# Kernel optimization log

Hardware: AMD Instinct MI355X
Metric: run time of the kernel (lower is better)

The kernel has to match this reference:

```python
import jax
import jax.numpy as jnp
from jax import lax

D_MODEL = 2048
BATCH = 2
SEQ = 8192
DEPTH = 2

GRID_W = 64
CTX_LEN = 256
HEAD_DIM = 128
ROPE_BASE = 10000.0
EPS = 1e-6
Q_BLOCK = 128
NEG = -1e30

A_HEADS = 8
A_KV_HEADS = 2
B_HEADS = 8
B_Q_RANK = 512
B_KV_RANK = 512
B_NOPE = 128
B_ROPE = 64
B_V = 128
C_HEADS = 8
C_KV_HEADS = 2
C_WINDOW = 128
D_HEADS = 8
NA_KH = 8
NA_KW = 16

A_IN = (A_HEADS + 2 * A_KV_HEADS) * HEAD_DIM
B_IN = B_Q_RANK + B_KV_RANK + B_ROPE
AB_IN = A_IN + B_IN
AB_MIX = A_HEADS * HEAD_DIM + B_HEADS * B_V
C_IN = (C_HEADS + 2 * C_KV_HEADS) * HEAD_DIM
D_IN = 3 * D_HEADS * HEAD_DIM
CD_IN = C_IN + D_IN
CD_MIX = (C_HEADS + D_HEADS) * HEAD_DIM
D_FF = -(-8 * D_MODEL // (3 * 256)) * 256
N_AB = (DEPTH + 1) // 2
N_CD = DEPTH // 2


def rmsnorm(x, g):
    xf = x.astype(jnp.float32)
    xf = xf * lax.rsqrt(jnp.mean(xf * xf, axis=-1, keepdims=True) + EPS)
    return (xf * g.astype(jnp.float32)).astype(x.dtype)


def modulate(n, shift, scale):
    return n * (1 + scale) + shift


def swiglu(u, wg, wu, wd):
    return (jax.nn.silu(u @ wg) * (u @ wu)) @ wd


def rope_2d(n_tok, dim, dtype):
    t = jnp.arange(n_tok, dtype=jnp.int32)
    row = (t // GRID_W).astype(jnp.float32)
    col = (t % GRID_W).astype(jnp.float32)
    half = dim // 2
    inv_freq = ROPE_BASE ** (-jnp.arange(0, half, 2, dtype=jnp.float32) / half)
    ar = row[:, None] * inv_freq[None, :]
    ac = col[:, None] * inv_freq[None, :]
    ang = jnp.concatenate([ar, ar, ac, ac], axis=-1)
    return jnp.cos(ang).astype(dtype), jnp.sin(ang).astype(dtype)


def apply_rope(x, cos, sin):
    x1, x2, x3, x4 = jnp.split(x, 4, axis=-1)
    rot = jnp.concatenate([-x2, x1, -x4, x3], axis=-1)
    return x * cos[:, None, :] + rot * sin[:, None, :]


def softmax_attend(q, k, v, scale):
    s = jnp.einsum('bqgrd,bkgd->bgrqk', q, k, preferred_element_type=jnp.float32) * scale
    p = jax.nn.softmax(s, axis=-1).astype(v.dtype)
    return jnp.einsum('bgrqk,bkgd->bqgrd', p, v)


def dense_blocked(q, k, v, scale):
    B, L = q.shape[:2]
    nb = L // Q_BLOCK
    qb = jnp.moveaxis(q.reshape((B, nb, Q_BLOCK) + q.shape[2:]), 1, 0)
    ob = lax.map(lambda qi: softmax_attend(qi, k, v, scale), qb)
    return jnp.moveaxis(ob, 0, 1).reshape((B, L) + ob.shape[3:])


def qkv_heads(p, n_q, n_kv, qn, kn):
    B, L = p.shape[:2]
    q, k, v = jnp.split(p, [n_q * HEAD_DIM, (n_q + n_kv) * HEAD_DIM], axis=-1)
    q = rmsnorm(q.reshape(B, L, n_q, HEAD_DIM), qn)
    k = rmsnorm(k.reshape(B, L, n_kv, HEAD_DIM), kn)
    return q, k, v.reshape(B, L, n_kv, HEAD_DIM)


def mixer_a(p_lat, p_ctx, qn, kn, cos, sin, need_ctx):
    B, L = p_lat.shape[:2]
    n_ctx = p_ctx.shape[1]
    R = A_HEADS // A_KV_HEADS
    scale = HEAD_DIM ** -0.5
    qc, kc, vc = qkv_heads(p_ctx, A_HEADS, A_KV_HEADS, qn, kn)
    ql, kl, vl = qkv_heads(p_lat, A_HEADS, A_KV_HEADS, qn, kn)
    ql = apply_rope(ql, cos, sin)
    kl = apply_rope(kl, cos, sin)
    k_all = jnp.concatenate([kc, kl], axis=1)
    v_all = jnp.concatenate([vc, vl], axis=1)
    o_lat = dense_blocked(ql.reshape(B, L, A_KV_HEADS, R, HEAD_DIM), k_all, v_all, scale).reshape(B, L, A_HEADS * HEAD_DIM)
    o_ctx = None
    if need_ctx:
        o_ctx = softmax_attend(qc.reshape(B, n_ctx, A_KV_HEADS, R, HEAD_DIM), kc, vc, scale).reshape(B, n_ctx, A_HEADS * HEAD_DIM)
    return o_lat, o_ctx


def mla_heads(p, qa_n, kva_n, w_uq, w_ukv, rope):
    B, L = p.shape[:2]
    cq, ckv, kr = jnp.split(p, [B_Q_RANK, B_Q_RANK + B_KV_RANK], axis=-1)
    q = (rmsnorm(cq, qa_n) @ w_uq).reshape(B, L, B_HEADS, B_NOPE + B_ROPE)
    kv = (rmsnorm(ckv, kva_n) @ w_ukv).reshape(B, L, B_HEADS, B_NOPE + B_V)
    q_nope, q_rope = jnp.split(q, [B_NOPE], axis=-1)
    k_nope, v = jnp.split(kv, [B_NOPE], axis=-1)
    kr = kr[:, :, None, :]
    if rope is not None:
        q_rope = apply_rope(q_rope, rope[0], rope[1])
        kr = apply_rope(kr, rope[0], rope[1])
    q = jnp.concatenate([q_nope, q_rope], axis=-1)[:, :, :, None, :]
    k = jnp.concatenate([k_nope, jnp.broadcast_to(kr, (B, L, B_HEADS, B_ROPE))], axis=-1)
    return q, k, v


def mixer_b(p_lat, p_ctx, qa_n, kva_n, w_uq, w_ukv, cos, sin, need_ctx):
    B, L = p_lat.shape[:2]
    n_ctx = p_ctx.shape[1]
    scale = (B_NOPE + B_ROPE) ** -0.5
    qc, kc, vc = mla_heads(p_ctx, qa_n, kva_n, w_uq, w_ukv, None)
    ql, kl, vl = mla_heads(p_lat, qa_n, kva_n, w_uq, w_ukv, (cos, sin))
    k_all = jnp.concatenate([kc, kl], axis=1)
    v_all = jnp.concatenate([vc, vl], axis=1)
    o_lat = dense_blocked(ql, k_all, v_all, scale).reshape(B, L, B_HEADS * B_V)
    o_ctx = None
    if need_ctx:
        o_ctx = softmax_attend(qc, kc, vc, scale).reshape(B, n_ctx, B_HEADS * B_V)
    return o_lat, o_ctx


def mixer_c(p_lat, p_ctx, qn, kn, sink, cos, sin, need_ctx):
    B, L = p_lat.shape[:2]
    n_ctx = p_ctx.shape[1]
    G, R = C_KV_HEADS, C_HEADS // C_KV_HEADS
    nb = L // Q_BLOCK
    scale = HEAD_DIM ** -0.5
    sink_gr = sink.reshape(G, R).astype(jnp.float32)
    qc, kc, vc = qkv_heads(p_ctx, C_HEADS, C_KV_HEADS, qn, kn)
    ql, kl, vl = qkv_heads(p_lat, C_HEADS, C_KV_HEADS, qn, kn)
    ql = apply_rope(ql, cos, sin)
    kl = apply_rope(kl, cos, sin)
    qb = ql.reshape(B, nb, Q_BLOCK, G, R, HEAD_DIM)

    def band(t):
        tp = jnp.pad(t, ((0, 0), (Q_BLOCK, Q_BLOCK), (0, 0), (0, 0)))
        tb = tp.reshape(B, nb + 2, Q_BLOCK, G, HEAD_DIM)
        return jnp.concatenate([tb[:, :-2], tb[:, 1:-1], tb[:, 2:]], axis=2)

    kb, vb = band(kl), band(vl)
    n_idx = jnp.arange(nb)[:, None, None]
    qpos = n_idx * Q_BLOCK + jnp.arange(Q_BLOCK)[None, :, None]
    kpos = (n_idx - 1) * Q_BLOCK + jnp.arange(3 * Q_BLOCK)[None, None, :]
    valid = (jnp.abs(kpos - qpos) <= C_WINDOW) & (kpos >= 0) & (kpos < L)
    s_win = jnp.einsum('bnqgrd,bnkgd->bngrqk', qb, kb, preferred_element_type=jnp.float32) * scale
    s_win = jnp.where(valid[None, :, None, None], s_win, NEG)
    s_ctx = jnp.einsum('bnqgrd,bkgd->bngrqk', qb, kc, preferred_element_type=jnp.float32) * scale
    s_sink = jnp.broadcast_to(sink_gr[None, None, :, :, None, None], s_ctx.shape[:-1] + (1,))
    p = jax.nn.softmax(jnp.concatenate([s_ctx, s_win, s_sink], axis=-1), axis=-1).astype(vb.dtype)
    o = (jnp.einsum('bngrqk,bkgd->bnqgrd', p[..., :n_ctx], vc)
         + jnp.einsum('bngrqk,bnkgd->bnqgrd', p[..., n_ctx:n_ctx + 3 * Q_BLOCK], vb))
    o_lat = o.reshape(B, L, C_HEADS * HEAD_DIM)
    o_ctx = None
    if need_ctx:
        qcg = qc.reshape(B, n_ctx, G, R, HEAD_DIM)
        s = jnp.einsum('bqgrd,bkgd->bgrqk', qcg, kc, preferred_element_type=jnp.float32) * scale
        s_sink_c = jnp.broadcast_to(sink_gr[None, :, :, None, None], s.shape[:-1] + (1,))
        pc = jax.nn.softmax(jnp.concatenate([s, s_sink_c], axis=-1), axis=-1)[..., :n_ctx].astype(vc.dtype)
        o_ctx = jnp.einsum('bgrqk,bkgd->bqgrd', pc, vc).reshape(B, n_ctx, C_HEADS * HEAD_DIM)
    return o_lat, o_ctx


def mixer_d(p_lat, p_ctx, qn, kn, rpb, need_ctx):
    B, L = p_lat.shape[:2]
    n_ctx = p_ctx.shape[1]
    rows = L // GRID_W
    kh = min(NA_KH, rows)
    scale = HEAD_DIM ** -0.5
    qc, kc, vc = qkv_heads(p_ctx, D_HEADS, D_HEADS, qn, kn)
    ql, kl, vl = qkv_heads(p_lat, D_HEADS, D_HEADS, qn, kn)
    grid = (B, rows, GRID_W, D_HEADS, HEAD_DIM)
    qg, kg, vg = ql.reshape(grid), kl.reshape(grid), vl.reshape(grid)
    cols = jnp.arange(GRID_W)
    col_start = jnp.clip(cols - NA_KW // 2, 0, GRID_W - NA_KW)
    col_idx = col_start[:, None] + jnp.arange(NA_KW)[None, :]
    bias_cols = rpb[:, :, col_idx - cols[:, None] + NA_KW - 1].astype(jnp.float32)

    def row_block(args):
        qr, r = args
        rs = jnp.clip(r - kh // 2, 0, rows - kh)
        kq = lax.dynamic_slice_in_dim(kg, rs, kh, axis=1)[:, :, col_idx]
        vq = lax.dynamic_slice_in_dim(vg, rs, kh, axis=1)[:, :, col_idx]
        s_nb = jnp.einsum('bchd,bicjhd->bhcij', qr, kq, preferred_element_type=jnp.float32) * scale
        di = rs + jnp.arange(kh) - r
        s_nb = s_nb + jnp.transpose(bias_cols[:, di + NA_KH - 1], (0, 2, 1, 3))[None]
        s_ctx = jnp.einsum('bchd,bkhd->bhck', qr, kc, preferred_element_type=jnp.float32) * scale
        s = jnp.concatenate([s_ctx, s_nb.reshape(B, D_HEADS, GRID_W, kh * NA_KW)], axis=-1)
        p = jax.nn.softmax(s, axis=-1).astype(vq.dtype)
        p_nb = p[..., n_ctx:].reshape(B, D_HEADS, GRID_W, kh, NA_KW)
        return (jnp.einsum('bhck,bkhd->bchd', p[..., :n_ctx], vc)
                + jnp.einsum('bhcij,bicjhd->bchd', p_nb, vq))

    o = lax.map(row_block, (jnp.moveaxis(qg, 1, 0), jnp.arange(rows)))
    o_lat = jnp.moveaxis(o, 0, 1).reshape(B, L, D_HEADS * HEAD_DIM)
    o_ctx = None
    if need_ctx:
        o_ctx = softmax_attend(qc[:, :, :, None, :], kc, vc, scale).reshape(B, n_ctx, D_HEADS * HEAD_DIM)
    return o_lat, o_ctx


def setup_inputs(seed: int = 0) -> dict:
    key = jax.random.key(seed)
    ks = iter(jax.random.split(key, 32))
    f32 = jnp.float32

    def nrm(shape, s=1.0):
        return jax.random.normal(next(ks), shape, f32) * s

    def gain(shape):
        return 1.0 + nrm(shape, 0.02)

    D = D_MODEL
    return {
        'x': nrm((BATCH, SEQ, D)),
        'c': nrm((BATCH, D)),
        'ctx': nrm((BATCH, CTX_LEN, D)),
        'c_ctx': nrm((D,)),
        'w_mod': nrm((DEPTH, D, 6 * D), D ** -0.5),
        'b_mod': nrm((DEPTH, 6 * D), 0.02),
        'g_mix_pre': gain((DEPTH, D)),
        'g_mix_post': gain((DEPTH, D)),
        'g_ffn_pre': gain((DEPTH, D)),
# ... rest of the reference not shown
```

## Files before the change

### kernel.hip

```cpp
#include <hip/hip_runtime.h>
#include <hip/hip_cooperative_groups.h>
#include <cstdio>
#include <cstdint>
namespace cg = cooperative_groups;
__device__ __forceinline__ int fresh_tid(int wave0) { int l; asm volatile("v_mbcnt_lo_u32_b32 %0, -1, 0\n\tv_mbcnt_hi_u32_b32 %0, -1, %0" : "=v"(l)); return wave0 * 64 + l; }
namespace pg8 {
#define PG8_LAS __attribute__((address_space(3)))
typedef unsigned short bf16_t;
typedef short bf16x8 __attribute__((ext_vector_type(8)));
typedef float f32x4 __attribute__((ext_vector_type(4)));
typedef unsigned u32x4 __attribute__((ext_vector_type(4)));
constexpr int BM = 256, BK = 64, HALF = 128, HTB = HALF * BK * 2  , STAGE_BYTES = 8 * HTB, NXCD = 8, WGM = 8;

__host__ __device__ __forceinline__ int lds_byte(int r, int c) { const int st = (r >> 4) * 2 + (c >> 5), rr = r & 15, cc = c & 31, ob = rr * 64 + cc * 2; return st * 1024 + (ob ^ (((ob >> 9) & 1) << 5)); }
__host__ __device__ __forceinline__ void stage_rc(int b, int& R, int& C) { const int st = b / 1024, sb = b % 1024, swz = sb ^ (((sb >> 9) & 1) << 5); R = (st >> 1) * 16 + swz / 64; C = (st & 1) * 32 + (swz % 64) / 2; }
__host__ __device__ __forceinline__ int perm32(int rho) { const int n = rho >> 4, i = rho & 15; return 8 * (i >> 2) + 4 * n + (i & 3); }

struct Unit { int pm, pn; };
struct Gemm { const bf16_t* A; const bf16_t* Bt; int M, N, K, lda, ldb, nNr; };
__host__ __device__ __forceinline__ Gemm mk_gemm(const bf16_t* A, const bf16_t* Bt, int M, int N, int K, int lda) { Gemm g; g.A = A; g.Bt = Bt; g.M = M; g.N = N; g.K = K; g.lda = lda; g.ldb = K; g.nNr = N / BM; return g; }

struct StaticOrder {
    int nM, nN, nwg, G, c;
    __host__ __device__ void init(int M, int N, int G_, int c_) { nM = M / BM; nN = N / BM; nwg = nM * nN; G = G_; c = c_; }
// ... 293 lines not shown
  else {
    if (t < a.nctx) return;
    if constexpr (MODE == 1) {
      const int kb = a.kpos0 + (t - a.nctx) * 64, qw = a.qpos0 + wid * 32;
      if (kb + 63 - qw <= 128 && qw + 31 - kb <= 128) return;
      const int q = qw + r32;
#pragma unroll
      for (int r = 0; r < 16; ++r) { const int d0 = kb + crow(r, hi) - q, d1 = d0 + 32;
        if (d0 > 128 || d0 < -128) p0[r] = -1e30f;
        if (d1 > 128 || d1 < -128) p1[r] = -1e30f; }
    } else {
      const int kr = a.klo + (t - a.nctx), rq = a.r0 + (wid >> 1);
      const int rs = min(max(rq - 4, 0), 120);
      if (kr < rs || kr >= rs + 8) {
#pragma unroll
        for (int r = 0; r < 16; ++r) { p0[r] = -1e30f; p1[r] = -1e30f; }
        return; }
      const int c = (wid & 1) * 32 + r32, cs = min(max(c - 8, 0), 48);
      int cb = 4 * hi - c + 63, vb = 4 * hi - cs;
      asm volatile("" : "+v"(cb), "+v"(vb));
      const float* bp = bias_lds + (kr - rq + 7) * 128 + cb;
#pragma unroll
      for (int r = 0; r < 16; ++r) { const int k0 = (r & 3) + 8 * (r >> 2), k1 = k0 + 32;
        const float b0 = bp[k0], b1 = bp[k1];
        p0[r] = ((unsigned)(k0 + vb) < 16u) ? fmaf(b0, a.inv_scale, p0[r]) : -1e30f;
        p1[r] = ((unsigned)(k1 + vb) < 16u) ? fmaf(b1, a.inv_scale, p1[r]) : -1e30f;
        if ((r & 3) == 3) SBAR(); }
    }
  }
}

template <int DQ, int MODE>
__device__ __forceinline__ void attn_unit(const Args& a, char* lds, const int wave0) {
  constexpr int SHM_K = KVBLK * DQ * 2, NQ = DQ / 16, OFF_K = 3 * SHM_V, OFF_WS = OFF_K + 2 * SHM_K;
  const int tid = fresh_tid(wave0), wid = tid >> 6, lane = tid & 63, r32 = lane & 31, hi = lane >> 5;
  char* V_lds = lds; char* K_lds = lds + OFF_K;
  float* ws = (float*)(lds + OFF_WS) + wid * 64; float* li_l = ws; float* al_l = ws + 32;
  float* bias_l = (float*)(lds + OFF_WS + 2048);
  if constexpr (MODE == 2) { if (tid < 465) bias_l[(tid / 31) * 128 + 48 + (tid % 31)] = a.rpb[tid]; }
  float m_reg = -1e30f, l_reg = 0; f32x16 o[4] = {}; bf16x8 qr[NQ];
  const float C = a.C, thr_raw = a.thr_raw;
  const bf16* Qw = a.Q + (long)(wid * QBLK + r32) * a.ldq + hi * 8;
#pragma unroll
  for (int d0 = 0; d0 < NQ; ++d0) qr[d0] = *reinterpret_cast<const bf16x8*>(Qw + d0 * 16);
  if constexpr (DQ == 128) {
    if (a.qgain) { float xf[8][8]; float ss = 0.f;
#pragma unroll
      for (int d0 = 0; d0 < 8; ++d0)
#pragma unroll
        for (int e = 0; e < 8; ++e) { xf[d0][e] = __uint_as_float(((unsigned)(unsigned short)qr[d0][e]) << 16); ss += xf[d0][e] * xf[d0][e]; }
      { auto rr = __builtin_amdgcn_permlane32_swap(__float_as_uint(ss), __float_as_uint(ss), false, false); ss = __uint_as_float(rr[0]) + __uint_as_float(rr[1]); }
      const float rstd = rsqrtf(ss * (1.0f / 128.0f) + 1e-6f);
#pragma unroll
      for (int d0 = 0; d0 < 8; ++d0) { const float* gp = a.qgain + d0 * 16 + hi * 8;
#pragma unroll
        for (int e = 0; e < 8; ++e) xf[d0][e] = xf[d0][e] * rstd * gp[e]; }
      if (a.qrope_t0 >= 0) { const int t = a.qrope_t0 + wid * QBLK + r32; const float prow = (float)(t >> 6), pcol = (float)(t & 63);
#pragma unroll
        for (int half = 0; half < 2; ++half)
#pragma unroll
          for (int blk = 0; blk < 2; ++blk)
#pragma unroll
            for (int e = 0; e < 8; ++e) { const int j = blk * 16 + hi * 8 + e, da = 4 * half + blk, db = da + 2;
              const float inv_freq = __builtin_amdgcn_exp2f(-(float)j * (13.287712379549449f / 32.0f)); float rev = (half ? pcol : prow) * inv_freq * 0.15915494309189535f; rev -= rintf(rev);
              const float sn = __builtin_amdgcn_sinf(rev), cs = __builtin_amdgcn_cosf(rev);
              const float x = xf[da][e], y = xf[db][e]; xf[da][e] = x * cs - y * sn; xf[db][e] = y * cs + x * sn; } }
#pragma unroll
      for (int d0 = 0; d0 < 8; ++d0) { bf16x8 w;
#pragma unroll
        for (int e = 0; e < 8; ++e) { unsigned u = __float_as_uint(xf[d0][e]); u = (u + 0x7fffu + ((u >> 16) & 1u)) >> 16; w[e] = (short)u; }
        qr[d0] = w; } } }
  if constexpr (DQ == 192) {
    if (a.qrope_t0 >= 0) { const int t = a.qrope_t0 + wid * QBLK + r32; const float prow = (float)(t >> 6), pcol = (float)(t & 63);
#pragma unroll
      for (int half = 0; half < 2; ++half) { bf16x8 xa = qr[8 + 2 * half], xb = qr[9 + 2 * half]; const float pos = half ? pcol : prow;
#pragma unroll
        for (int e = 0; e < 8; ++e) { const int j = hi * 8 + e;
          const float inv_freq = __builtin_amdgcn_exp2f(-(float)j * (13.287712379549449f / 16.0f)); float rev = pos * inv_freq * 0.15915494309189535f; rev -= rintf(rev);
          const float sn = __builtin_amdgcn_sinf(rev), cs = __builtin_amdgcn_cosf(rev);
          const float x = __uint_as_float(((unsigned)(unsigned short)xa[e]) << 16), y = __uint_as_float(((unsigned)(unsigned short)xb[e]) << 16);
          const float nx = x * cs - y * sn, ny = y * cs + x * sn; unsigned ux = __float_as_uint(nx), uy = __float_as_uint(ny);
          ux = (ux + 0x7fffu + ((ux >> 16) & 1u)) >> 16; uy = (uy + 0x7fffu + ((uy >> 16) & 1u)) >> 16; xa[e] = (short)ux; xb[e] = (short)uy; }
        qr[8 + 2 * half] = xa; qr[9 + 2 * half] = xb; } } }
  const int sr = tid >> 4, sc = (tid & 15) * 8, vst0 = v_st(sr, sc), vst1 = v_st(32 + sr, sc);
  const int sr2 = tid >> 3, sc2 = (tid & 7) * 8;
  const int vb0 = (int)(uintptr_t)V_lds + v_rd_base(lane);
  int kx[4];
#pragma unroll
  for (int q = 0; q < 4; ++q) kx[q] = (int)(uintptr_t)K_lds + r32 * (DQ * 2) + ((q * 32 + hi * 16) ^ ((r32 & 7) << 4));
  bf16x8 s_vs0, s_vs1, s_ks0, s_ks1, s_ks2;
  const int vo0 = sr * a.ldv + sc, vo1 = (32 + sr) * a.ldv + sc, ko0 = sr * a.ldk + sc, ko1 = (32 + sr) * a.ldk + sc, ko2 = sr2 * a.ldk2 + sc2;
#define KROW(t) ((t) < a.nctx ? a.ctx_row0 + 64 * (t) : a.lat_row0 + 64 * ((t) - a.nctx))
#define SLOAD(t) do { const long kr_ = KROW(t); const bf16* vp_ = a.V + kr_ * a.ldv; const bf16* kp_ = a.K + kr_ * a.ldk; \
    s_vs0 = *reinterpret_cast<const bf16x8*>(vp_ + vo0); s_vs1 = *reinterpret_cast<const bf16x8*>(vp_ + vo1); \
    s_ks0 = *reinterpret_cast<const bf16x8*>(kp_ + ko0); s_ks1 = *reinterpret_cast<const bf16x8*>(kp_ + ko1); \
    if constexpr (DQ == 192) s_ks2 = *reinterpret_cast<const bf16x8*>(a.K2 + kr_ * a.ldk2 + ko2); } while (0)
#define SWRITE(t) do { char* vd_ = V_lds + ((t) % 3) * SHM_V; char* kd_ = K_lds + ((t) & 1) * SHM_K; \
    *(bf16x8*)(vd_ + vst0) = s_vs0; *(bf16x8*)(vd_ + vst1) = s_vs1; \
    *(bf16x8*)(kd_ + kswz<DQ>(sr, sc * 2)) = s_ks0; *(bf16x8*)(kd_ + kswz<DQ>(32 + sr, sc * 2)) = s_ks1; \
    if constexpr (DQ == 192) *(bf16x8*)(kd_ + kswz<DQ>(sr2, 256 + sc2 * 2)) = s_ks2; } while (0)
#define RESC(al) do { if (__any((al) < 1.f)) { if (hi == 0) al_l[r32] = (al); asm volatile("s_waitcnt lgkmcnt(0)" ::: "memory"); \
    _Pragma("unroll") for (int d = 0; d < 4; ++d) _Pragma("unroll") for (int r = 0; r < 16; ++r) o[d][r] *= al_l[crow(r, hi)]; } } while (0)
  f32x16 pA0, pA1, pB0, pB1; float mnA, mnB, alA, alB; bf16x8 pa0, pa1, pa2, pa3; const int NT = a.NT;
#define STEP(j, PN0, PN1, MNN, ALN, PP0, PP1, ALP) do { const int j_ = (j); \
    __syncthreads(); \
    if (j_ + 1 < NT) SWRITE(j_ + 1); \
    SBAR(); qkt<DQ>(PN0, PN1, kx, (j_ & 1) * SHM_K, qr); maskf<MODE>(PN0, PN1, j_, a, wid, r32, hi, bias_l); \
    finishSM(PP0, PP1, ALP, l_reg, pa0, pa1, pa2, pa3); SBAR(); \
    if (j_ + 2 < NT) SLOAD(j_ + 2); SBAR(); \
    pv_d0(o, vb0 + ((j_ - 1) % 3) * SHM_V, pa0, pa1, pa2, pa3); partialSM(PN0, PN1, m_reg, MNN, ALN, C, thr_raw); \
    RESC(ALN); } while (0)
  SLOAD(0); SWRITE(0); SLOAD(1); SWRITE(1); if (2 < NT) SLOAD(2);
  __syncthreads();
  qkt<DQ>(pA0, pA1, kx, 0, qr); maskf<MODE>(pA0, pA1, 0, a, wid, r32, hi, bias_l); partialSM(pA0, pA1, m_reg, mnA, alA, C, thr_raw);
  for (int j = 1; j + 1 < NT; j += 2) {
    STEP(j, pB0, pB1, mnB, alB, pA0, pA1, alA);
    STEP(j + 1, pA0, pA1, mnA, alA, pB0, pB1, alB);
  }
  STEP(NT - 1, pB0, pB1, mnB, alB, pA0, pA1, alA);
  finishSM(pB0, pB1, alB, l_reg, pa0, pa1, pa2, pa3); SBAR();
  pv_d0(o, vb0 + ((NT - 1) % 3) * SHM_V, pa0, pa1, pa2, pa3);
  if constexpr (MODE == 1) l_reg += __builtin_amdgcn_exp2f(a.sink_l2 - m_reg * C);
  if (hi == 0) li_l[r32] = l_reg; asm volatile("s_waitcnt lgkmcnt(0)" ::: "memory");
  float rli[16];
#pragma unroll
  for (int r = 0; r < 16; ++r) rli[r] = __builtin_amdgcn_rcpf(li_l[crow(r, hi)]);
  bf16* Ow = a.O + (long)(wid * QBLK) * a.ldo;
#pragma unroll
  for (int r = 0; r < 16; ++r) { const int orow = crow(r, hi);
#pragma unroll
    for (int d0 = 0; d0 < 4; ++d0) { const float v = o[d0][r] * rli[r]; unsigned u = __float_as_uint(v); u = (u + 0x7fffu + ((u >> 16) & 1u)) >> 16; Ow[(long)orow * a.ldo + d0 * 32 + r32] = (bf16)u; } }
  __syncthreads();
#undef KROW
#undef SLOAD
#undef SWRITE
#undef RESC
#undef STEP
}
#undef SBAR
}
#define LAS __attribute__((address_space(3)))
typedef unsigned short bf16;
typedef float f32x4 __attribute__((ext_vector_type(4)));
typedef unsigned v4u __attribute__((ext_vector_type(4)));
typedef unsigned v2u __attribute__((ext_vector_type(2)));
constexpr int NWAVES = 8, NTHR = 512;
constexpr int DM = 2048, SEQ = 8192, NCTX = 256, MLAT = 2 * SEQ, MALL = MLAT + 2 * NCTX, DFF = 5632;
constexpr int N_IN0 = 2816, N_IN1 = 4608, N_UQ = 1536, N_UKV = 2048, N_GU = 2 * DFF;
constexpr float EPS = 1e-6f;
constexpr size_t MiB = 1u << 20;
constexpr size_t WS_MOD = 0, WS_BAR = 512 * 1024, BAR_BYTES = 16384;
constexpr size_t WS_WIN0 = 1 * MiB, WS_WUQ = WS_WIN0 + 11 * MiB, WS_WUKV = WS_WUQ + 2 * MiB, WS_WOUT0 = WS_WUKV + 2 * MiB, WS_WIN1 = WS_WOUT0 + 8 * MiB, WS_WOUT1 = WS_WIN1 + 18 * MiB,
                 WS_WGU = WS_WOUT1 + 8 * MiB, WS_WD = WS_WGU + 88 * MiB, WS_HCTX = WS_WD + 44 * MiB;
constexpr size_t WS_UO = WS_HCTX + 4 * MiB;
constexpr size_t WS_OB = WS_UO + 66 * MiB;
constexpr size_t WS_BIG = WS_UO + 132 * MiB;
constexpr size_t WS_QB = WS_BIG + 91 * MiB, WS_KVB = WS_BIG + 141 * MiB, WS_UB = WS_BIG + 149 * MiB, WS_END = WS_BIG + 215 * MiB;
static_assert((size_t)MALL * DM * 2 == 66 * MiB && (size_t)MALL * N_IN0 * 2 <= 91 * MiB && (size_t)MALL * N_UQ * 2 <= 50 * MiB && (size_t)MALL * N_IN1 * 2 <= 149 * MiB && (size_t)MALL * DFF * 2 <= 215 * MiB, "ws map");

__device__ __forceinline__ unsigned f2bf(float f) { unsigned u = __builtin_bit_cast(unsigned, f); return (u + 0x7fffu + ((u >> 16) & 1u)) >> 16; }
__device__ __forceinline__ unsigned pk2(float lo, float hi) { return f2bf(lo) | (f2bf(hi) << 16); }
__device__ __forceinline__ float bf2f(bf16 v) { return __uint_as_float(((unsigned)v) << 16); }
__device__ __forceinline__ float wave_sum(float v, int lane) {
#pragma unroll
    for (int o = 1; o < 64; o <<= 1) v += __int_as_float(__builtin_amdgcn_ds_bpermute((lane ^ o) << 2, __float_as_int(v)));
    return v;
}
__device__ __forceinline__ float silu_f(float x) { return x / (1.0f + __expf(-x)); }

#define GAS __attribute__((address_space(1)))
#define XB_TMO      128
#define XB_XCNT(j)  (256  + 64 * (j))
#define XB_XSUB(j)  (1280 + 64 * (j))
#define XB_XGEN(j)  (2304 + 64 * (j))
#define XB_TOP      3328
#define XB_TOPGEN   3392
#define XCD_BAR_WORDS 3456
#define XB_SPIN_CAP (1u << 18)

__device__ __forceinline__ unsigned xb_ld(unsigned* p)              { return __hip_atomic_load(p, __ATOMIC_RELAXED, __HIP_MEMORY_SCOPE_AGENT); }
__device__ __forceinline__ unsigned xb_add(unsigned* p, unsigned v) { return __hip_atomic_fetch_add(p, v, __ATOMIC_RELAXED, __HIP_MEMORY_SCOPE_AGENT); }
__device__ __forceinline__ unsigned xb_xcc_id() { return (unsigned)__builtin_amdgcn_s_getreg((3 << 11) | 20) & 0xFu; }
#define XB_SPIN(cond, bar) do { unsigned _sp = 0; while (cond) { __builtin_amdgcn_s_sleep(1); \
    if ((++_sp & 255u) == 0u) { if (xb_ld(&(bar)[XB_TMO])) break; if (_sp > XB_SPIN_CAP) { atomicAdd(&(bar)[XB_TMO], 1u); break; } } } } while (0)

struct XcdBarrier {
    unsigned* bar; unsigned x;
    volatile LAS unsigned* st;
};

__device__ __forceinline__ XcdBarrier xcd_barrier_post(unsigned* bar, volatile LAS unsigned* st) {
    XcdBarrier b; b.bar = bar; b.x = xb_xcc_id(); b.st = st;
    if (threadIdx.x == 0) (void)xb_add(&bar[XB_XCNT(b.x)], 1u);
    return b;
}
__device__ __forceinline__ void xcd_barrier_complete(unsigned* bar, unsigned x, unsigned& nloc, unsigned& nx) {
    const unsigned G = gridDim.x * gridDim.y * gridDim.z;
    unsigned sum, cnt, mine, sp = 0u;
    for (;;) {
        sum = 0u; cnt = 0u; mine = 0u;
#pragma unroll
        for (unsigned j = 0; j < 16; ++j) { const unsigned c = xb_ld(&bar[XB_XCNT(j)]); sum += c; cnt += (c > 0u) ? 1u : 0u; mine = (j == x) ? c : mine; }
        if (sum == G) break;
        __builtin_amdgcn_s_sleep(1);
        if ((++sp & 255u) == 0u) { if (xb_ld(&bar[XB_TMO])) break; if (sp > XB_SPIN_CAP) { atomicAdd(&bar[XB_TMO], 1u); break; } }
    }
    nloc = mine > 0u ? mine : 1u; nx = cnt > 0u ? cnt : 1u;
}

__device__ __forceinline__ void xcd_barrier(const XcdBarrier& b) {
    asm volatile("s_waitcnt vmcnt(0)" ::: "memory");
    __syncthreads();
    if (threadIdx.x == 0) {
        unsigned* bar = b.bar;
        __builtin_amdgcn_s_waitcnt(0);
        unsigned nloc = b.st[0], nx = b.st[1];
        if (nloc == 0u) { xcd_barrier_complete(bar, b.x, nloc, nx); b.st[0] = nloc; b.st[1] = nx; }
        const unsigned old = xb_add(&bar[XB_XSUB(b.x)], 1u);
        const unsigned gen = old / nloc;
        if (old + 1u == (gen + 1u) * nloc) {
            __builtin_amdgcn_fence(__ATOMIC_RELEASE, "agent");
            asm volatile("s_waitcnt vmcnt(0)" ::: "memory");
            const unsigned og = xb_add(&bar[XB_TOP], 1u);
            const unsigned tg = og / nx;
            if (og + 1u == (tg + 1u) * nx) xb_add(&bar[XB_TOPGEN], 1u);
            else XB_SPIN(xb_ld(&bar[XB_TOPGEN]) == tg, bar);
            __builtin_amdgcn_fence(__ATOMIC_ACQUIRE, "agent");
            xb_add(&bar[XB_XGEN(b.x)], 1u);
            asm volatile("s_waitcnt vmcnt(0)" ::: "memory");
        } else {
            XB_SPIN(xb_ld(&bar[XB_XGEN(b.x)]) == gen, bar);
            __builtin_amdgcn_fence(__ATOMIC_ACQUIRE, "agent");
            asm volatile("s_waitcnt vmcnt(0)" ::: "memory");
        }
    }
    __syncthreads();
}

struct KArgs { const float* in[29]; float* out; unsigned char* ws; };
typedef const __attribute__((address_space(4))) KArgs* KAP;
__device__ __forceinline__ KAP kargs() { KAP p = (KAP)__builtin_amdgcn_kernarg_segment_ptr(); asm volatile("" : "+s"(p)); return p; }

__device__ __forceinline__ void transpose_item(const float* W, int K, int N, bf16* WT, int k0, int n0, int drow0, LAS float* scr, int lane) {
#pragma unroll 8
    for (int i = 0; i < 32; ++i) { const int kk = 2 * i + (lane >> 5); scr[kk * 33 + (lane & 31)] = W[(size_t)(k0 + kk) * N + n0 + (lane & 31)]; }
    asm volatile("s_waitcnt lgkmcnt(0)" ::: "memory");
    const int c = lane & 7;
#pragma unroll
    for (int j = 0; j < 4; ++j) { const int n = (lane >> 3) + 8 * j; const LAS float* s = scr + (8 * c) * 33 + n;
        v4u o; o.x = pk2(s[0 * 33], s[1 * 33]); o.y = pk2(s[2 * 33], s[3 * 33]); o.z = pk2(s[4 * 33], s[5 * 33]); o.w = pk2(s[6 * 33], s[7 * 33]);
        *(v4u*)(WT + (size_t)(drow0 + n) * K + k0 + 8 * c) = o; }
    asm volatile("s_waitcnt lgkmcnt(0)" ::: "memory");
}
__device__ __forceinline__ bool conv_matrix(int& it, const float* W, int K, int N, bf16* WT, int mode, LAS float* scr, int lane) {
    const int nblk = N / 32, items = (K / 64) * nblk;
    if (it >= items) { it -= items; return false; }
    const int kb = it / nblk, nb = it % nblk, n0 = 32 * nb;
    const int drow0 = mode == 0 ? n0 : ((n0 >> 7) * 256 + (mode == 2 ? 128 : 0) + (n0 & 127));
    transpose_item(W, K, N, WT, 64 * kb, n0, drow0, scr, lane);
    return true;
}
__device__ __forceinline__ void p0_weights(KAP a, LAS unsigned char* lds, int gw, int NGW, int wave, int lane) {
    LAS float* scr = (LAS float*)(lds + wave * 8704);
    unsigned char* ws = a->ws;
    constexpr int I_TOTAL = (2048 / 64) * (2624 / 32) + (512 / 64) * (1536 / 32) + (512 / 64) * (2048 / 32) + 2 * (2048 / 64) * (2048 / 32) + (2048 / 64) * (4608 / 32)
                          + 4 * (2048 / 64) * (DFF / 32) + 2 * (DFF / 64) * (2048 / 32);
    for (int item = gw; item < I_TOTAL; item += NGW) {
        int it = item;
        if (conv_matrix(it, a->in[13], 2048, 2624, (bf16*)(ws + WS_WIN0), 0, scr, lane)) continue;
        if (conv_matrix(it, a->in[19], 512, 1536, (bf16*)(ws + WS_WUQ), 0, scr, lane)) continue;
        if (conv_matrix(it, a->in[20], 512, 2048, (bf16*)(ws + WS_WUKV), 0, scr, lane)) continue;
        if (conv_matrix(it, a->in[14], 2048, 2048, (bf16*)(ws + WS_WOUT0), 0, scr, lane)) continue;
        if (conv_matrix(it, a->in[21], 2048, 4608, (bf16*)(ws + WS_WIN1), 0, scr, lane)) continue;
        if (conv_matrix(it, a->in[22], 2048, 2048, (bf16*)(ws + WS_WOUT1), 0, scr, lane)) continue;
        if (conv_matrix(it, a->in[10], 2048, DFF, (bf16*)(ws + WS_WGU), 1, scr, lane)) continue;
        if (conv_matrix(it, a->in[10] + (size_t)2048 * DFF, 2048, DFF, (bf16*)(ws + WS_WGU + 44 * MiB), 1, scr, lane)) continue;
        if (conv_matrix(it, a->in[11], 2048, DFF, (bf16*)(ws + WS_WGU), 2, scr, lane)) continue;
        if (conv_matrix(it, a->in[11] + (size_t)2048 * DFF, 2048, DFF, (bf16*)(ws + WS_WGU + 44 * MiB), 2, scr, lane)) continue;
        if (conv_matrix(it, a->in[12], DFF, 2048, (bf16*)(ws + WS_WD), 0, scr, lane)) continue;
        conv_matrix(it, a->in[12] + (size_t)2048 * DFF, DFF, 2048, (bf16*)(ws + WS_WD + 22 * MiB), 0, scr, lane);
    }
}
__device__ __forceinline__ void p0_mod(KAP a, LAS unsigned char* lds, int tid) {
    LAS float* sv = (LAS float*)lds;
    LAS float* red = (LAS float*)(lds + 24576);
    const int blk = blockIdx.x; if (blk >= 256) return;
    const int layer = blk >> 7, col0 = (blk & 127) * 96;
    for (int i = tid; i < 3 * 2048; i += NTHR) { const int v = i >> 11, k = i & 2047; const float x = v < 2 ? a->in[1][v * 2048 + k] : a->in[3][k]; sv[i] = silu_f(x); }
    __syncthreads();
    const int c4 = tid % 24, ks = tid / 24;
    if (ks < 21) {
        const float* W = a->in[4] + (size_t)layer * 2048 * 12288 + col0 + 4 * c4;
        f32x4 a0 = {0, 0, 0, 0}, a1 = a0, a2 = a0;
#pragma unroll 4
        for (int k = ks; k < 2048; k += 21) { const f32x4 w = *(const f32x4*)(W + (size_t)k * 12288); a0 += w * sv[k]; a1 += w * sv[2048 + k]; a2 += w * sv[4096 + k]; }
        LAS float* r = red + ks * 288 + 4 * c4;
        *(LAS f32x4*)(r) = a0; *(LAS f32x4*)(r + 96) = a1; *(LAS f32x4*)(r + 192) = a2;
    }
    __syncthreads();
    if (tid < 288) { float s = 0.f;
        for (int q = 0; q < 21; ++q) s += red[q * 288 + tid];
        const int v = tid / 96, j = tid % 96;
        ((float*)(a->ws + WS_MOD))[(size_t)(layer * 3 + v) * 12288 + col0 + j] = s + a->in[5][layer * 12288 + col0 + j]; }
    __syncthreads();
}
__device__ __forceinline__ void store_u(bf16* urow, int lane, const f32x4 (&v)[8], float rstd, const float* g, const float* sh, const float* sc) {
#pragma unroll
    for (int j = 0; j < 8; ++j) { const int ci = 256 * j + 4 * lane; const f32x4 g4 = *(const f32x4*)(g + ci), s4 = *(const f32x4*)(sc + ci), h4 = *(const f32x4*)(sh + ci);
        const f32x4 t = (v[j] * rstd * g4) * (1.0f + s4) + h4; v2u w; w.x = pk2(t[0], t[1]); w.y = pk2(t[2], t[3]); *(v2u*)(urow + ci) = w; }
}
__device__ __forceinline__ void pass_pre(const float* hlat, const float* hctx, const float* g, const float* mod, int sh_off, int sc_off, bf16* U, int nrows, int gw, int NGW, int lane) {
    for (int m0 = gw; m0 < nrows; m0 += 2 * NGW) {
        int mr[2]; mr[0] = m0; mr[1] = m0 + NGW; const bool two = mr[1] < nrows; if (!two) mr[1] = m0;
        f32x4 v[2][8]; float ss[2];
#pragma unroll
        for (int r = 0; r < 2; ++r) { const int m = mr[r]; const float* src = m < MLAT ? hlat + (size_t)m * DM : hctx + (size_t)(m - MLAT) * DM;
#pragma unroll
            for (int j = 0; j < 8; ++j) v[r][j] = *(const f32x4*)(src + 256 * j + 4 * lane); }
#pragma unroll
        for (int r = 0; r < 2; ++r) { ss[r] = 0.f;
#pragma unroll
            for (int j = 0; j < 8; ++j) ss[r] += (v[r][j][0] * v[r][j][0] + v[r][j][1] * v[r][j][1]) + (v[r][j][2] * v[r][j][2] + v[r][j][3] * v[r][j][3]); }
#pragma unroll
        for (int r = 0; r < 2; ++r) { if (r == 1 && !two) break; const int m = mr[r]; const float* mv = mod + (m < MLAT ? (m >> 13) : 2) * 12288;
            const float rstd = rsqrtf(wave_sum(ss[r], lane) * (1.0f / DM) + EPS);
            store_u(U + (size_t)m * DM, lane, v[r], rstd, g, mv + sh_off, mv + sc_off); }
    }
}
__device__ __forceinline__ void pass_post(const bf16* o16, const float* opart, const float* hlat, const float* hctx, float* olat, float* octx, const float* gpost, const float* mod, int gt_off,
                                          const float* gpre, const float* modu, int sh_off, int sc_off, bf16* U, int nrows, int gw, int NGW, int lane) {
    for (int m0 = gw; m0 < nrows; m0 += 2 * NGW) {
        int mr[2]; mr[0] = m0; mr[1] = m0 + NGW; const bool two = mr[1] < nrows; if (!two) mr[1] = m0;
        f32x4 v[2][8], hh[2][8]; float ss[2];
#pragma unroll
        for (int r = 0; r < 2; ++r) { const int m = mr[r]; ss[r] = 0.f;
            const float* hs = m < MLAT ? hlat + (size_t)m * DM : hctx + (size_t)(m - MLAT) * DM;
            if (m < MLAT) { const bf16* orow = o16 + (size_t)m * DM;
#pragma unroll
                for (int j = 0; j < 8; ++j) { const v2u raw = *(const v2u*)(orow + 256 * j + 4 * lane);
                    v[r][j] = (f32x4){__uint_as_float(raw.x << 16), __uint_as_float(raw.x & 0xffff0000u), __uint_as_float(raw.y << 16), __uint_as_float(raw.y & 0xffff0000u)}; }
            } else { const float* orow = opart + (size_t)(m - MLAT) * DM;
#pragma unroll
                for (int j = 0; j < 8; ++j) { const int ci = 256 * j + 4 * lane;
                    v[r][j] = (*(const f32x4*)(orow + ci) + *(const f32x4*)(orow + ci + (size_t)512 * DM)) + (*(const f32x4*)(orow + ci + (size_t)1024 * DM) + *(const f32x4*)(orow + ci + (size_t)1536 * DM)); } }
#pragma unroll
            for (int j = 0; j < 8; ++j) hh[r][j] = *(const f32x4*)(hs + 256 * j + 4 * lane);
        }
#pragma unroll
        for (int r = 0; r < 2; ++r)
#pragma unroll
            for (int j = 0; j < 8; ++j) ss[r] += (v[r][j][0] * v[r][j][0] + v[r][j][1] * v[r][j][1]) + (v[r][j][2] * v[r][j][2] + v[r][j][3] * v[r][j][3]);
#pragma unroll
        for (int r = 0; r < 2; ++r) { const int m = mr[r]; if (r == 1 && !two) break;
            float* hd = m < MLAT ? olat + (size_t)m * DM : octx + (size_t)(m - MLAT) * DM; const int vi = (m < MLAT ? (m >> 13) : 2); const float* mv = mod + vi * 12288;
            const float rstd = rsqrtf(wave_sum(ss[r], lane) * (1.0f / DM) + EPS); float s2 = 0.f;
#pragma unroll
            for (int j = 0; j < 8; ++j) { const int ci = 256 * j + 4 * lane; const f32x4 g4 = *(const f32x4*)(gpost + ci), t4 = *(const f32x4*)(mv + gt_off + ci);
                const f32x4 nv = hh[r][j] + t4 * (v[r][j] * rstd * g4); v[r][j] = nv; *(f32x4*)(hd + ci) = nv; s2 += (nv[0] * nv[0] + nv[1] * nv[1]) + (nv[2] * nv[2] + nv[3] * nv[3]); }
            if (U) { const float* mu = modu + vi * 12288; const float rstd2 = rsqrtf(wave_sum(s2, lane) * (1.0f / DM) + EPS); store_u(U + (size_t)m * DM, lane, v[r], rstd2, gpre, mu + sh_off, mu + sc_off); }
        }
    }
}
__device__ __forceinline__ void rope_cs(float pos, int j, float inv_nf, float& cs, float& sn) {
    const float inv_freq = __builtin_amdgcn_exp2f(-(float)j * inv_nf * 13.287712379549449f);
    float rev = pos * inv_freq * 0.15915494309189535f; rev -= rintf(rev);
    sn = __builtin_amdgcn_sinf(rev); cs = __builtin_amdgcn_cosf(rev);
}
template <int NH> __device__ __forceinline__ void heads_load(const bf16* base, int ia, float (&x)[NH], float (&y)[NH]) {
#pragma unroll
    for (int h = 0; h < NH; ++h) { x[h] = bf2f(base[h * 128 + ia]); y[h] = bf2f(base[h * 128 + ia + 32]); }
}
template <int NH> __device__ __forceinline__ void heads_finish(bf16* base, int ia, float (&x)[NH], float (&y)[NH], const float* gain, bool rope, float cs, float sn, int lane) {
    const float ga = gain[ia], gb = gain[ia + 32];
#pragma unroll
    for (int h = 0; h < NH; ++h) {
        const float rstd = rsqrtf(wave_sum(x[h] * x[h] + y[h] * y[h], lane) * (1.0f / 128.0f) + EPS);
        float a = x[h] * rstd * ga, b = y[h] * rstd * gb;
        if (rope) { const float na = a * cs - b * sn, nb = b * cs + a * sn; a = na; b = nb; }
// ... 4 lines not shown
    for (int i = 0; i < 4; ++i) { x[2 * i] = __uint_as_float(raw[i] << 16); x[2 * i + 1] = __uint_as_float(raw[i] & 0xffff0000u); }
}
__device__ __forceinline__ void norm512_finish(bf16* p, const float (&x)[8], const float* gain, int lane) {
    float ss = 0.f;
#pragma unroll
    for (int i = 0; i < 8; ++i) ss += x[i] * x[i];
    const float rstd = rsqrtf(wave_sum(ss, lane) * (1.0f / 512.0f) + EPS);
    const f32x4 g0 = *(const f32x4*)(gain + 8 * lane), g1 = *(const f32x4*)(gain + 8 * lane + 4);
    v4u w; w.x = pk2(x[0] * rstd * g0[0], x[1] * rstd * g0[1]); w.y = pk2(x[2] * rstd * g0[2], x[3] * rstd * g0[3]); w.z = pk2(x[4] * rstd * g1[0], x[5] * rstd * g1[1]); w.w = pk2(x[6] * rstd * g1[2], x[7] * rstd * g1[3]);
    *(v4u*)(p + 8 * lane) = w;
}
__device__ __forceinline__ void rope64(bf16* p, float prow, float pcol, int l32) {
    const int j = l32 & 15, s = (l32 >> 4) & 1, ia = 32 * s + j, ib = ia + 16;
    const float x = bf2f(p[ia]), y = bf2f(p[ib]); float cs, sn; rope_cs(s ? pcol : prow, j, 1.0f / 16.0f, cs, sn);
    p[ia] = (bf16)f2bf(x * cs - y * sn); p[ib] = (bf16)f2bf(y * cs + x * sn);
}
__device__ __forceinline__ void prep_ab(bf16* P, const float* aqn, const float* akn, const float* bqn, const float* bkvn, int gw, int NGW, int lane) {
    const int ia = 64 * (lane >> 5) + (lane & 31);
    for (int m = gw; m < MALL; m += NGW) {
        bf16* row = P + (size_t)m * N_IN0; const bool lat = m < MLAT; const int t = m & (SEQ - 1); const float pr = (float)(t >> 6), pc = (float)(t & 63);
        float xk[2], yk[2], c1[8], c2[8];
        heads_load<2>(row + 1024, ia, xk, yk);
        unpack8(*(const v4u*)(row + 1536 + 8 * lane), c1); unpack8(*(const v4u*)(row + 2048 + 8 * lane), c2);
        if (lat && lane < 32) rope64(row + 2560, pr, pc, lane);
        float cs = 1.f, sn = 0.f; if (lat) rope_cs((lane >> 5) ? pc : pr, lane & 31, 1.0f / 32.0f, cs, sn);
        heads_finish<2>(row + 1024, ia, xk, yk, akn, lat, cs, sn, lane);
        norm512_finish(row + 1536, c1, bqn, lane); norm512_finish(row + 2048, c2, bkvn, lane);
    }
}
__device__ __forceinline__ void prep_qb(bf16* QB, int gw, int NGW, int lane) {
    for (int m = gw; m < MLAT; m += NGW) {
        bf16* row = QB + (size_t)m * N_UQ; const int t = m & (SEQ - 1); const float pr = (float)(t >> 6), pc = (float)(t & 63);
#pragma unroll
        for (int i = 0; i < 4; ++i) rope64(row + (2 * i + (lane >> 5)) * 192 + 128, pr, pc, lane & 31);
    }
}
__device__ __forceinline__ void prep_cd(bf16* P, const float* cqn, const float* ckn, const float* dqn, const float* dkn, int gw, int NGW, int lane) {
    const int ia = 64 * (lane >> 5) + (lane & 31);
    for (int m = gw; m < MALL; m += NGW) {
        bf16* row = P + (size_t)m * N_IN1; const bool lat = m < MLAT; const int t = m & (SEQ - 1); const float pr = (float)(t >> 6), pc = (float)(t & 63);
        float cs = 1.f, sn = 0.f; if (lat) rope_cs((lane >> 5) ? pc : pr, lane & 31, 1.0f / 32.0f, cs, sn);
        float xk[2], yk[2], xd[8], yd[8];
        heads_load<2>(row + 1024, ia, xk, yk); heads_load<8>(row + 2560, ia, xd, yd);
        heads_finish<2>(row + 1024, ia, xk, yk, ckn, lat, cs, sn, lane); heads_finish<8>(row + 2560, ia, xd, yd, dkn, false, 1.f, 0.f, lane);
    }
}
constexpr float LOG2E = 1.4426950408889634f;
__device__ __forceinline__ void attn_phase_ab(const bf16* P0, const bf16* QB, const bf16* KVB, bf16* OB, const float* aqn, char* lds, const int wave0) {
    const int c = blockIdx.x, G = gridDim.x;
    for (int id = c; id < 1024 + 32; id += G) {
        att::Args a{};
        int mixer, b, h, qrow0, NT;
        if (id < 1024) { const int rnd = id >> 8, cc = id & 255; mixer = rnd >> 1; b = rnd & 1; h = cc & 7; qrow0 = b * SEQ + (cc >> 3) * 256; NT = 132; }
        else { const int cc = id - 1024; mixer = cc >> 4; b = (cc >> 3) & 1; h = cc & 7; qrow0 = MLAT + b * NCTX; NT = 4; }
        a.NT = NT; a.nctx = 4; a.ctx_row0 = MLAT + b * NCTX; a.lat_row0 = b * SEQ; a.ldo = DM; a.qrope_t0 = (id < 1024) ? (qrow0 - b * SEQ) : -1;
        if (mixer == 0) {
            a.Q = P0 + (size_t)qrow0 * N_IN0 + h * 128; a.ldq = N_IN0; a.K = P0 + 1024 + (h >> 2) * 128; a.ldk = N_IN0; a.K2 = nullptr; a.ldk2 = 0; a.V = P0 + 1280 + (h >> 2) * 128; a.ldv = N_IN0;
            a.O = OB + (size_t)qrow0 * DM + h * 128; const float scale = 0.08838834764831845f; a.C = scale * LOG2E; a.thr_raw = 8.0f / scale; a.qgain = aqn;

#ifndef DIS_A
            att::attn_unit<128, 0>(a, lds, wave0);
#endif

        } else {
            a.Q = QB + (size_t)qrow0 * N_UQ + h * 192; a.ldq = N_UQ; a.K = KVB + h * 256; a.ldk = N_UKV; a.K2 = P0 + 2560; a.ldk2 = N_IN0; a.V = KVB + h * 256 + 128; a.ldv = N_UKV;
            a.O = OB + (size_t)qrow0 * DM + 1024 + h * 128; const float scale = 0.07216878364870322f; a.C = scale * LOG2E; a.thr_raw = 8.0f / scale;

#ifndef DIS_B
            att::attn_unit<192, 0>(a, lds, wave0);
#endif

        }
    }
}
__device__ __forceinline__ void attn_phase_cd(const bf16* P1, bf16* OB, const float* sink, const float* rpb, const float* cqn, const float* dqn, char* lds, const int wave0) {
    const int c = blockIdx.x, G = gridDim.x;
    for (int id = c; id < 1024; id += G) {
        att::Args a{};
        const int rnd = id >> 8, cc = id & 255, mixer = rnd >> 1, b = rnd & 1, h = cc & 7, qb = cc >> 3, qrow0 = b * SEQ + qb * 256;
        a.nctx = 4; a.ctx_row0 = MLAT + b * NCTX; a.ldo = DM; a.ldq = a.ldk = a.ldv = N_IN1; a.K2 = nullptr; a.ldk2 = 0;
        const float scale = 0.08838834764831845f; a.C = scale * LOG2E; a.thr_raw = 8.0f / scale; a.inv_scale = 1.0f / scale;
        if (mixer == 0) {
            const int kbase = min(max(qb * 256 - 128, 0), SEQ - 512);
            a.NT = 12; a.lat_row0 = b * SEQ + kbase; a.qpos0 = qb * 256; a.kpos0 = kbase; a.sink_l2 = sink[h] * LOG2E;
            a.qgain = cqn; a.qrope_t0 = qb * 256; a.Q = P1 + (size_t)qrow0 * N_IN1 + h * 128; a.K = P1 + 1024 + (h >> 2) * 128; a.V = P1 + 1280 + (h >> 2) * 128; a.O = OB + (size_t)qrow0 * DM + h * 128;

#ifndef DIS_C
            att::attn_unit<128, 1>(a, lds, wave0);
#endif

        } else {
            const int r0 = qb * 4, klo = min(max(r0 - 4, 0), 116);
            a.NT = 16; a.lat_row0 = b * SEQ + klo * 64; a.r0 = r0; a.klo = klo; a.rpb = rpb + h * (15 * 31);
            a.qgain = dqn; a.qrope_t0 = -1; a.Q = P1 + (size_t)qrow0 * N_IN1 + 1536 + h * 128; a.K = P1 + 2560 + h * 128; a.V = P1 + 3584 + h * 128; a.O = OB + (size_t)qrow0 * DM + 1024 + h * 128;

#ifndef DIS_D
            att::attn_unit<128, 2>(a, lds, wave0);
#endif

        }
    }
}

__global__ void __launch_bounds__(NTHR, 2) fwd_megakernel(KArgs args) {
    extern __shared__ __attribute__((aligned(16))) unsigned char lds[];
    cg::grid_group grid = cg::this_grid();
    LAS unsigned char* ldsl = (LAS unsigned char*)lds;
    const int wave0 = __builtin_amdgcn_readfirstlane(threadIdx.x >> 6);
    const int G = gridDim.x, NGW = G * NWAVES;
#define PHASE_IDS() const int tid = fresh_tid(wave0); const int lane = tid & 63, wave = __builtin_amdgcn_readfirstlane(tid >> 6), gw = blockIdx.x * NWAVES + wave; (void)wave; (void)gw; (void)lane
#define WSB (kargs()->ws)
#define x_ (kargs()->in[0])
#define ctx_ (kargs()->in[2])
#define out_ (kargs()->out)
#define hctx_ ((float*)(WSB + WS_HCTX))
#define MOD_ ((const float*)(WSB + WS_MOD))
#define UA_ ((bf16*)(WSB + WS_UO))
#define OB_ ((bf16*)(WSB + WS_OB))
#define FB_ ((bf16*)(WSB + WS_UO))
#define FP_ ((float*)(WSB + WS_UO + 64 * MiB))
#define OFB_ ((bf16*)(WSB + WS_BIG))
#define OFP_ ((float*)(WSB + WS_BIG + 128 * MiB))
#define PB_ ((bf16*)(WSB + WS_BIG))
#define OF_ ((float*)(WSB + WS_BIG))
#define ACT_ ((bf16*)(WSB + WS_BIG))
#define QB_ ((bf16*)(WSB + WS_QB))
#define KVB_ ((bf16*)(WSB + WS_KVB))
#define UB_ ((bf16*)(WSB + WS_UB))
#ifndef PROBE_G
#define PROBE_G 1
#endif
#ifndef PROBE_A
#define PROBE_A 1
#endif
#ifndef PROBE_S
#define PROBE_S 1
#endif
#define GSYNC() do { for (int s_ = 0; s_ < PROBE_S; ++s_) { xcd_barrier(bar); } } while (0)
    volatile LAS unsigned* MISC = (volatile LAS unsigned*)(ldsl + 131072 + 64);
    if (threadIdx.x < 2) MISC[threadIdx.x] = 0u;
    __syncthreads();
    grid.sync();
    XcdBarrier bar = xcd_barrier_post((unsigned*)(kargs()->ws + WS_BAR), MISC);

    for (int rep_ = 0; rep_ < PROBE_S; ++rep_) {
    { PHASE_IDS(); p0_mod(kargs(), ldsl, tid); }
    { PHASE_IDS(); p0_weights(kargs(), ldsl, gw, NGW, wave, lane); }
    }
    GSYNC();
    { PHASE_IDS(); pass_pre(x_, ctx_, kargs()->in[6], MOD_, 0, DM, UA_, MALL, gw, NGW, lane); }
    GSYNC();
    for (int L = 0; L < 2; ++L) {

        const int Mrows = L == 0 ? MALL : MLAT;
        { pg8::Gemm g = pg8::mk_gemm(L == 0 ? UA_ : UB_, (const bf16*)(WSB + (L == 0 ? WS_WIN0 : WS_WIN1)), MALL, L == 0 ? N_IN0 : N_IN1, DM, DM);
          pg8::StaticOrder S; S.init(g.M, g.N, G, (int)blockIdx.x); pg8::EpiBf16 E{PB_, g.N};
          for (int rep_ = 0; rep_ < PROBE_G; ++rep_) pg8::gemm_phase<pg8::EpiBf16, pg8::StaticOrder, true, true>(ldsl, g, S, E, wave0); }
        GSYNC();
        if (L == 0) {
            { PHASE_IDS(); prep_ab(PB_, kargs()->in[15], kargs()->in[16], kargs()->in[17], kargs()->in[18], gw, NGW, lane); }
            GSYNC();
            for (int q = 0; q < 2; ++q) {
                pg8::Gemm g = pg8::mk_gemm(PB_ + (q == 0 ? 1536 : 2048), (const bf16*)(WSB + (q == 0 ? WS_WUQ : WS_WUKV)), MALL, q == 0 ? N_UQ : N_UKV, 512, N_IN0);
                pg8::StaticOrder S; S.init(g.M, g.N, G, (int)blockIdx.x); pg8::EpiBf16 E{q == 0 ? QB_ : KVB_, g.N};
                for (int rep_ = 0; rep_ < PROBE_G; ++rep_) pg8::gemm_phase<pg8::EpiBf16, pg8::StaticOrder, true, true>(ldsl, g, S, E, wave0);
            }
            GSYNC();
// ... 56 lines not shown
```

Baseline: 4.783 ms.

## Stream attention K/V tiles into LDS with direct global-to-LDS loads

The attention unit's K/V staging, which loaded through registers and then wrote to LDS, is replaced with global_load_lds_dwordx4 DMA that writes straight into the swizzled LDS layout. Per-lane source offsets are precomputed to reproduce the swizzle, and the pipeline now waits on vmcnt before each barrier instead of doing a separate register-store phase. This saves VGPRs and LDS write instructions, but makes each step wait for the prefetch issued one step earlier rather than two, which may expose load latency. Weight-transpose and modulation-GEMV loads are also marked nontemporal, with the GEMV unroll raised to 8.

```diff
diff --git a/kernel.hip b/kernel.hip
--- a/kernel.hip
+++ b/kernel.hip
@@ -399,36 +399,38 @@
           const float nx = x * cs - y * sn, ny = y * cs + x * sn; unsigned ux = __float_as_uint(nx), uy = __float_as_uint(ny);
           ux = (ux + 0x7fffu + ((ux >> 16) & 1u)) >> 16; uy = (uy + 0x7fffu + ((uy >> 16) & 1u)) >> 16; xa[e] = (short)ux; xb[e] = (short)uy; }
         qr[8 + 2 * half] = xa; qr[9 + 2 * half] = xb; } } }
-  const int sr = tid >> 4, sc = (tid & 15) * 8, vst0 = v_st(sr, sc), vst1 = v_st(32 + sr, sc);
-  const int sr2 = tid >> 3, sc2 = (tid & 7) * 8;
   const int vb0 = (int)(uintptr_t)V_lds + v_rd_base(lane);
   int kx[4];
 #pragma unroll
   for (int q = 0; q < 4; ++q) kx[q] = (int)(uintptr_t)K_lds + r32 * (DQ * 2) + ((q * 32 + hi * 16) ^ ((r32 & 7) << 4));
-  bf16x8 s_vs0, s_vs1, s_ks0, s_ks1, s_ks2;
-  const int vo0 = sr * a.ldv + sc, vo1 = (32 + sr) * a.ldv + sc, ko0 = sr * a.ldk + sc, ko1 = (32 + sr) * a.ldk + sc, ko2 = sr2 * a.ldk2 + sc2;
+  constexpr int KP = DQ / 64;
+  int koff[KP]; bool kk2[KP]; int voff[2];
+#pragma unroll
+  for (int i = 0; i < KP; ++i) { const int q = (wid * KP + i) * 64 + lane, row = q / (DQ / 8), cs = q % (DQ / 8), c = cs ^ (row & 7);
+    kk2[i] = (DQ == 192) && c >= 16; koff[i] = kk2[i] ? row * a.ldk2 + (c - 16) * 8 : row * a.ldk + c * 8; }
+#pragma unroll
+  for (int i = 0; i < 2; ++i) { const int q = (wid * 2 + i) * 64 + lane, sub = q >> 5, within = q & 31, kk = (sub >> 2) * 8 + (within >> 2), c = (sub & 3) * 32 + (within & 3) * 8;
+    const int k = (kk & ~0xC) | ((kk & 4) << 1) | ((kk & 8) >> 1); voff[i] = k * a.ldv + c; }
+  const unsigned kdst0 = (unsigned)(uintptr_t)K_lds + (unsigned)(wid * KP) * 1024u, vdst0 = (unsigned)(uintptr_t)V_lds + (unsigned)(wid * 2) * 1024u;
 #define KROW(t) ((t) < a.nctx ? a.ctx_row0 + 64 * (t) : a.lat_row0 + 64 * ((t) - a.nctx))
-#define SLOAD(t) do { const long kr_ = KROW(t); const bf16* vp_ = a.V + kr_ * a.ldv; const bf16* kp_ = a.K + kr_ * a.ldk; \
-    s_vs0 = *reinterpret_cast<const bf16x8*>(vp_ + vo0); s_vs1 = *reinterpret_cast<const bf16x8*>(vp_ + vo1); \
-    s_ks0 = *reinterpret_cast<const bf16x8*>(kp_ + ko0); s_ks1 = *reinterpret_cast<const bf16x8*>(kp_ + ko1); \
-    if constexpr (DQ == 192) s_ks2 = *reinterpret_cast<const bf16x8*>(a.K2 + kr_ * a.ldk2 + ko2); } while (0)
-#define SWRITE(t) do { char* vd_ = V_lds + ((t) % 3) * SHM_V; char* kd_ = K_lds + ((t) & 1) * SHM_K; \
-    *(bf16x8*)(vd_ + vst0) = s_vs0; *(bf16x8*)(vd_ + vst1) = s_vs1; \
-    *(bf16x8*)(kd_ + kswz<DQ>(sr, sc * 2)) = s_ks0; *(bf16x8*)(kd_ + kswz<DQ>(32 + sr, sc * 2)) = s_ks1; \
-    if constexpr (DQ == 192) *(bf16x8*)(kd_ + kswz<DQ>(sr2, 256 + sc2 * 2)) = s_ks2; } while (0)
+#define GLDS16(gsrc, ldst) do { unsigned keep_; asm volatile("s_mov_b32 %0, m0\n\ts_mov_b32 m0, %2\n\ts_nop 0\n\tglobal_load_lds_dwordx4 %1, off\n\ts_mov_b32 m0, %0" : "=&s"(keep_) : "v"(gsrc), "s"(ldst) : "memory"); } while (0)
+#define DMA(t) do { const long kr_ = KROW(t); const unsigned kd_ = (unsigned)__builtin_amdgcn_readfirstlane((int)(kdst0 + (unsigned)(((t) & 1) * SHM_K))), vd_ = (unsigned)__builtin_amdgcn_readfirstlane((int)(vdst0 + (unsigned)(((t) % 3) * SHM_V))); \
+    const bf16* vp_ = a.V + kr_ * a.ldv; const bf16* kp_ = a.K + kr_ * a.ldk; const bf16* kp2_ = (DQ == 192) ? a.K2 + kr_ * a.ldk2 : kp_; \
+    _Pragma("unroll") for (int i_ = 0; i_ < KP; ++i_) { const bf16* g_ = ((DQ == 192) && kk2[i_] ? kp2_ : kp_) + koff[i_]; GLDS16(g_, kd_ + (unsigned)i_ * 1024u); } \
+    _Pragma("unroll") for (int i_ = 0; i_ < 2; ++i_) GLDS16(vp_ + voff[i_], vd_ + (unsigned)i_ * 1024u); } while (0)
+#define WAIT_BAR() asm volatile("s_waitcnt vmcnt(0) lgkmcnt(0)\n\ts_barrier" ::: "memory")
 #define RESC(al) do { if (__any((al) < 1.f)) { if (hi == 0) al_l[r32] = (al); asm volatile("s_waitcnt lgkmcnt(0)" ::: "memory"); \
     _Pragma("unroll") for (int d = 0; d < 4; ++d) _Pragma("unroll") for (int r = 0; r < 16; ++r) o[d][r] *= al_l[crow(r, hi)]; } } while (0)
   f32x16 pA0, pA1, pB0, pB1; float mnA, mnB, alA, alB; bf16x8 pa0, pa1, pa2, pa3; const int NT = a.NT;
 #define STEP(j, PN0, PN1, MNN, ALN, PP0, PP1, ALP) do { const int j_ = (j); \
-    __syncthreads(); \
-    if (j_ + 1 < NT) SWRITE(j_ + 1); \
+    WAIT_BAR();                            \
+    if (j_ + 1 < NT) DMA(j_ + 1);          \
     SBAR(); qkt<DQ>(PN0, PN1, kx, (j_ & 1) * SHM_K, qr); maskf<MODE>(PN0, PN1, j_, a, wid, r32, hi, bias_l); \
     finishSM(PP0, PP1, ALP, l_reg, pa0, pa1, pa2, pa3); SBAR(); \
-    if (j_ + 2 < NT) SLOAD(j_ + 2); SBAR(); \
     pv_d0(o, vb0 + ((j_ - 1) % 3) * SHM_V, pa0, pa1, pa2, pa3); partialSM(PN0, PN1, m_reg, MNN, ALN, C, thr_raw); \
     RESC(ALN); } while (0)
-  SLOAD(0); SWRITE(0); SLOAD(1); SWRITE(1); if (2 < NT) SLOAD(2);
-  __syncthreads();
+  DMA(0); DMA(1);
+  WAIT_BAR();
   qkt<DQ>(pA0, pA1, kx, 0, qr); maskf<MODE>(pA0, pA1, 0, a, wid, r32, hi, bias_l); partialSM(pA0, pA1, m_reg, mnA, alA, C, thr_raw);
   for (int j = 1; j + 1 < NT; j += 2) {
     STEP(j, pB0, pB1, mnB, alB, pA0, pA1, alA);
@@ -447,10 +449,11 @@
   for (int r = 0; r < 16; ++r) { const int orow = crow(r, hi);
 #pragma unroll
     for (int d0 = 0; d0 < 4; ++d0) { const float v = o[d0][r] * rli[r]; unsigned u = __float_as_uint(v); u = (u + 0x7fffu + ((u >> 16) & 1u)) >> 16; Ow[(long)orow * a.ldo + d0 * 32 + r32] = (bf16)u; } }
-  __syncthreads();
+  asm volatile("s_waitcnt lgkmcnt(0)\n\ts_barrier" ::: "memory");
 #undef KROW
-#undef SLOAD
-#undef SWRITE
+#undef GLDS16
+#undef DMA
+#undef WAIT_BAR
 #undef RESC
 #undef STEP
 }
@@ -560,7 +563,7 @@
 
 __device__ __forceinline__ void transpose_item(const float* W, int K, int N, bf16* WT, int k0, int n0, int drow0, LAS float* scr, int lane) {
 #pragma unroll 8
-    for (int i = 0; i < 32; ++i) { const int kk = 2 * i + (lane >> 5); scr[kk * 33 + (lane & 31)] = W[(size_t)(k0 + kk) * N + n0 + (lane & 31)]; }
+    for (int i = 0; i < 32; ++i) { const int kk = 2 * i + (lane >> 5); scr[kk * 33 + (lane & 31)] = __builtin_nontemporal_load(W + (size_t)(k0 + kk) * N + n0 + (lane & 31)); }
     asm volatile("s_waitcnt lgkmcnt(0)" ::: "memory");
     const int c = lane & 7;
 #pragma unroll
@@ -609,8 +612,8 @@
     if (ks < 21) {
         const float* W = a->in[4] + (size_t)layer * 2048 * 12288 + col0 + 4 * c4;
         f32x4 a0 = {0, 0, 0, 0}, a1 = a0, a2 = a0;
-#pragma unroll 4
-        for (int k = ks; k < 2048; k += 21) { const f32x4 w = *(const f32x4*)(W + (size_t)k * 12288); a0 += w * sv[k]; a1 += w * sv[2048 + k]; a2 += w * sv[4096 + k]; }
+#pragma unroll 8
+        for (int k = ks; k < 2048; k += 21) { const f32x4 w = __builtin_nontemporal_load((const f32x4*)(W + (size_t)k * 12288)); a0 += w * sv[k]; a1 += w * sv[2048 + k]; a2 += w * sv[4096 + k]; }
         LAS float* r = red + ks * 288 + 4 * c4;
         *(LAS f32x4*)(r) = a0; *(LAS f32x4*)(r + 96) = a1; *(LAS f32x4*)(r + 192) = a2;
     }
@@ -781,7 +784,7 @@
         const float scale = 0.08838834764831845f; a.C = scale * LOG2E; a.thr_raw = 8.0f / scale; a.inv_scale = 1.0f / scale;
         if (mixer == 0) {
             const int kbase = min(max(qb * 256 - 128, 0), SEQ - 512);
-            a.NT = 12; a.lat_row0 = b * SEQ + kbase; a.qpos0 = qb * 256; a.kpos0 = kbase; a.sink_l2 = sink[h] * LOG2E;
+            a.NT = 12; a.lat_row0 = b * SEQ + kbase; a.qpos0 = qb * 256; a.kpos0 = kbase; a.sink_l2 = __uint_as_float((unsigned)__builtin_amdgcn_readfirstlane((int)__float_as_uint(sink[h]))) * LOG2E;
             a.qgain = cqn; a.qrope_t0 = qb * 256; a.Q = P1 + (size_t)qrow0 * N_IN1 + h * 128; a.K = P1 + 1024 + (h >> 2) * 128; a.V = P1 + 1280 + (h >> 2) * 128; a.O = OB + (size_t)qrow0 * DM + h * 128;
 
 #ifndef DIS_C
```

Result: no change. 4.749 ms (-0.7%).
